# Kernel optimization log

Measured on AMD Instinct MI355X. Metric: run time of the kernel, lower is better.

Reference implementation:

```python
import jax
import jax.numpy as jnp
from jax import lax
import numpy as np

D_MODEL = 1024
BATCH = 4
SEQ = 4096
DEPTH = 1

HG_HEADS = 8
HG_DK = 128
HG_DV = 128
HG_WIDTH = HG_HEADS * HG_DK
HG_VWIDTH = HG_HEADS * HG_DV
HG_CHUNK = 64
NSA_HEADS = 16
NSA_KV = 4
NSA_GROUP = NSA_HEADS // NSA_KV
NSA_DH = 64
NSA_WIDTH = NSA_HEADS * NSA_DH
NSA_KVW = NSA_KV * NSA_DH
CMP_LEN = 32
CMP_STRIDE = 16
CMP_HIDDEN = 256
SEL_BLOCK = 64
SEL_TOPK = 16
WINDOW = 512
Q_BLOCK = 64
ROPE_THETA = 500000.0
ROPE_DIM = NSA_DH // 4
D_FF = 4 * D_MODEL
PLE_DIM = 256
EPS = 1e-6
NEG = -1e30

IN_SIZES = [HG_WIDTH, HG_WIDTH, HG_VWIDTH, HG_VWIDTH,
            NSA_WIDTH, 6 * NSA_KVW, 3 * NSA_HEADS,
            D_MODEL, D_MODEL]
N_IN = int(sum(IN_SIZES))
SPLIT_POINTS = [int(v) for v in np.cumsum(IN_SIZES)[:-1]]


def rms_norm(x, w):
    xf = x.astype(jnp.float32)
    y = xf * lax.rsqrt(jnp.mean(xf * xf, axis=-1, keepdims=True) + EPS)
    return y.astype(x.dtype) * w


def masked_softmax(s, mask):
    s = jnp.where(mask, s.astype(jnp.float32), NEG)
    pr = jax.nn.softmax(s, axis=-1)
    return jnp.where(mask, pr, 0.0)


def rope_tables(T):
    half = ROPE_DIM // 2
    inv = jnp.asarray(ROPE_THETA ** (-np.arange(half) * 2.0 / ROPE_DIM), jnp.float32)
    ang = jnp.arange(T, dtype=jnp.float32)[:, None] * inv[None, :]
    return jnp.cos(ang), jnp.sin(ang)


def apply_partial_rope(x, cos, sin):
    half = ROPE_DIM // 2
    extra = x.ndim - 3
    shp = (cos.shape[0],) + (1,) * extra + (half,)
    c = cos.reshape(shp).astype(x.dtype)
    s = sin.reshape(shp).astype(x.dtype)
    x1 = x[..., :half]
    x2 = x[..., half:ROPE_DIM]
    rest = x[..., ROPE_DIM:]
    return jnp.concatenate([x1 * c - x2 * s, x2 * c + x1 * s, rest], axis=-1)


def hgrn2_mixer(q, f_pre, i_in, g, lb, gnorm_w):
    B, T, _ = q.shape
    n = T // HG_CHUNK
    f32 = jnp.float32
    qf = jax.nn.silu(q.astype(f32)) * (HG_DK ** -0.5)
    forget = lb + (1.0 - lb) * jax.nn.sigmoid(f_pre.astype(f32))
    k = 1.0 - forget
    logf = jnp.log(forget)

    def heads(t, d):
        return t.reshape(B, n, HG_CHUNK, HG_HEADS, d).transpose(1, 0, 3, 2, 4)

    qc, kc, lc = heads(qf, HG_DK), heads(k, HG_DK), heads(logf, HG_DK)
    vc = heads(i_in.astype(f32), HG_DV)
    causal = jnp.tril(jnp.ones((HG_CHUNK, HG_CHUNK), dtype=bool))

    def step(S, inp):
        qj, kj, vj, lj = inp
        b = jnp.cumsum(lj, axis=2)
        o_inter = jnp.einsum('bhtk,bhkv->bhtv', qj * jnp.exp(b), S)
        rel = b[:, :, :, None, :] - b[:, :, None, :, :]
        decay = jnp.exp(jnp.where(causal[:, :, None], rel, -jnp.inf))
        A = jnp.einsum('bhtk,bhsk,bhtsk->bhts', qj, kj, decay)
        o = o_inter + jnp.einsum('bhts,bhsv->bhtv', A, vj)
        b_last = b[:, :, -1:, :]
        S = jnp.exp(b_last[:, :, 0, :, None]) * S + jnp.einsum(
            'bhsk,bhsv->bhkv', kj * jnp.exp(b_last - b), vj)
        return S, o

    S0 = jnp.zeros((B, HG_HEADS, HG_DK, HG_DV), f32)
    _, o = lax.scan(step, S0, (qc, kc, vc, lc))
    o = o.transpose(1, 0, 3, 2, 4).reshape(B, T, HG_HEADS, HG_DV)
    gh = g.astype(f32).reshape(B, T, HG_HEADS, HG_DV)
    o = rms_norm(o, gnorm_w.astype(f32)) * jax.nn.silu(gh)
    return o.reshape(B, T, HG_VWIDTH).astype(q.dtype)


def nsa_mixer(q, kc, vc, ks, vs, kw, vw, gates, pe_k, pe_v, wk1, wk2, wv1, wv2):
    B, T, _ = q.shape
    G, R, Dh = NSA_KV, NSA_GROUP, NSA_DH
    scale = Dh ** -0.5
    cos, sin = rope_tables(T)
    q = q.reshape(B, T, G, R, Dh) * scale
    q_rot = apply_partial_rope(q, cos, sin)
    kvh = lambda t: t.reshape(B, T, G, Dh)
    ks = apply_partial_rope(kvh(ks), cos, sin)
    kw = apply_partial_rope(kvh(kw), cos, sin)

    n_cmp = (T - CMP_LEN) // CMP_STRIDE + 1
    blk_idx = np.arange(n_cmp)[:, None] * CMP_STRIDE + np.arange(CMP_LEN)[None, :]
    cmp_end = blk_idx[:, -1]

    def compress(t, pe, w1, w2):
        blocks = kvh(t)[:, blk_idx] + pe[:, None, :]
        flat = blocks.transpose(0, 1, 3, 2, 4).reshape(B, n_cmp, G, CMP_LEN * Dh)
        out = jax.nn.gelu(flat @ w1) @ w2
        return out.transpose(0, 2, 1, 3)

    k_cmp = compress(kc, pe_k, wk1, wk2)
    v_cmp = compress(vc, pe_v, wv1, wv2)

    n_sel = T // SEL_BLOCK
    top = min(SEL_TOPK, n_sel)
    sel_start = np.arange(n_sel) * SEL_BLOCK
    overlap = jnp.asarray(((blk_idx[:, :1] < sel_start[None, :] + SEL_BLOCK)
                           & (cmp_end[:, None] >= sel_start[None, :])).astype(np.float32))
    ks_blocks = ks.transpose(0, 2, 1, 3).reshape(B, G, n_sel, SEL_BLOCK * Dh)
    vs_blocks = kvh(vs).transpose(0, 2, 1, 3).reshape(B, G, n_sel, SEL_BLOCK * Dh)
    sel_ids = jnp.arange(n_sel)

    pad = ((0, 0), (0, 0), (WINDOW, 0), (0, 0))
    kw_pad = jnp.pad(kw.transpose(0, 2, 1, 3), pad)
    vw_pad = jnp.pad(kvh(vw).transpose(0, 2, 1, 3), pad)

    q_all = q.transpose(0, 2, 3, 1, 4)
    qr_all = q_rot.transpose(0, 2, 3, 1, 4)

    def block(c):
        s0 = c * Q_BLOCK
        t_pos = s0 + jnp.arange(Q_BLOCK)
        qb = lax.dynamic_slice_in_dim(q_all, s0, Q_BLOCK, axis=3)
        qr = lax.dynamic_slice_in_dim(qr_all, s0, Q_BLOCK, axis=3)
        s = jnp.einsum('bgrqd,bgnd->bgrqn', qb, k_cmp)
        p_cmp = masked_softmax(s, cmp_end[None, :] <= t_pos[:, None])
        o_cmp = jnp.einsum('bgrqn,bgnd->bgrqd', p_cmp, v_cmp)
        imp = jnp.einsum('bgrqn,ns->bgqs', p_cmp, overlap)
        cur = t_pos // SEL_BLOCK
        forced = ((sel_ids[None, :] == 0) | (sel_ids[None, :] == cur[:, None])
                  | (sel_ids[None, :] == cur[:, None] - 1))
        causal_blk = sel_ids[None, :] * SEL_BLOCK <= t_pos[:, None]
        imp = jnp.where(forced, jnp.inf, imp)
        imp = jnp.where(causal_blk, imp, -jnp.inf)
        _, idx = lax.top_k(imp, top)
        flat_idx = idx.reshape(B, G, Q_BLOCK * top, 1)
        kg = jnp.take_along_axis(ks_blocks, flat_idx, axis=2).reshape(
            B, G, Q_BLOCK, top * SEL_BLOCK, Dh)
        vg = jnp.take_along_axis(vs_blocks, flat_idx, axis=2).reshape(
            B, G, Q_BLOCK, top * SEL_BLOCK, Dh)
        key_pos = (idx[..., None] * SEL_BLOCK + jnp.arange(SEL_BLOCK)).reshape(
            B, G, Q_BLOCK, top * SEL_BLOCK)
        m_sel = (key_pos <= t_pos[None, None, :, None])[:, :, None]
        s = jnp.einsum('bgrqd,bgqkd->bgrqk', qr, kg)
        o_sel = jnp.einsum('bgrqk,bgqkd->bgrqd', masked_softmax(s, m_sel), vg)
        kwb = lax.dynamic_slice_in_dim(kw_pad, s0, WINDOW + Q_BLOCK, axis=2)
        vwb = lax.dynamic_slice_in_dim(vw_pad, s0, WINDOW + Q_BLOCK, axis=2)
        wpos = s0 - WINDOW + jnp.arange(WINDOW + Q_BLOCK)
        diff = t_pos[:, None] - wpos[None, :]
        m_win = (diff >= 0) & (diff < WINDOW) & (wpos[None, :] >= 0)
        s = jnp.einsum('bgrqd,bgkd->bgrqk', qr, kwb)
        o_win = jnp.einsum('bgrqk,bgkd->bgrqd', masked_softmax(s, m_win), vwb)
        return o_cmp, o_sel, o_win

    o_cmp, o_sel, o_win = lax.map(block, jnp.arange(T // Q_BLOCK))
    to_bthd = lambda o: o.transpose(1, 0, 4, 2, 3, 5).reshape(B, T, NSA_HEADS, Dh)
    gt = jax.nn.sigmoid(gates.astype(jnp.float32)).reshape(B, T, 3, NSA_HEADS, 1)
    out = (gt[:, :, 0] * to_bthd(o_cmp) + gt[:, :, 1] * to_bthd(o_sel)
           + gt[:, :, 2] * to_bthd(o_win))
    return out.reshape(B, T, NSA_WIDTH).astype(q.dtype)


def setup_inputs(seed: int = 0) -> dict:
    key = jax.random.key(seed)
    k = jax.random.split(key, 24)
    f32 = jnp.float32
    nrm = lambda kk, shape, sc: jax.random.normal(kk, shape, f32) * sc
    gain = lambda kk, n: 1.0 + 0.05 * jax.random.normal(kk, (DEPTH, n), f32)
    return {
        "x": nrm(k[0], (BATCH, SEQ, D_MODEL), 1.0),
        "p": nrm(k[1], (DEPTH, BATCH, SEQ, PLE_DIM), 1.0),
        "w_in": nrm(k[2], (DEPTH, D_MODEL, N_IN), D_MODEL ** -0.5),
        "w_branch_a": nrm(k[3], (DEPTH, HG_VWIDTH, D_MODEL), HG_VWIDTH ** -0.5),
        "w_branch_b": nrm(k[4], (DEPTH, NSA_WIDTH, D_MODEL), NSA_WIDTH ** -0.5),
        "w_out": nrm(k[5], (DEPTH, D_MODEL, D_MODEL), D_MODEL ** -0.5),
        "norm_pre_mix": gain(k[6], D_MODEL),
        "norm_post_mix": gain(k[7], D_MODEL),
        "norm_pre_mlp": gain(k[8], D_MODEL),
        "norm_post_mlp": gain(k[9], D_MODEL),
        "hg_lb_logits": nrm(k[10], (DEPTH + 1, HG_WIDTH), 0.5),
        "hg_gnorm": gain(k[11], HG_DV),
        "cmp_pe_k": nrm(k[12], (DEPTH, CMP_LEN, NSA_DH), 0.1),
        "cmp_pe_v": nrm(k[13], (DEPTH, CMP_LEN, NSA_DH), 0.1),
        "cmp_wk1": nrm(k[14], (DEPTH, CMP_LEN * NSA_DH, CMP_HIDDEN), (CMP_LEN * NSA_DH) ** -0.5),
        "cmp_wk2": nrm(k[15], (DEPTH, CMP_HIDDEN, NSA_DH), CMP_HIDDEN ** -0.5),
        "cmp_wv1": nrm(k[16], (DEPTH, CMP_LEN * NSA_DH, CMP_HIDDEN), (CMP_LEN * NSA_DH) ** -0.5),
        "cmp_wv2": nrm(k[17], (DEPTH, CMP_HIDDEN, NSA_DH), CMP_HIDDEN ** -0.5),
        "w_up": nrm(k[18], (DEPTH, D_MODEL, D_FF), D_MODEL ** -0.5),
        "w_down": nrm(k[19], (DEPTH, D_FF, D_MODEL), D_FF ** -0.5),
        "w_ple": nrm(k[20], (DEPTH, PLE_DIM, D_MODEL), PLE_DIM ** -0.5),
        "w_ple_gate": nrm(k[21], (DEPTH, D_MODEL, D_MODEL), D_MODEL ** -0.5),
# ... rest of the reference not shown
```

## Files before the change

### kernel.hip

```cpp
#include <hip/hip_runtime.h>
#include <hip/hip_cooperative_groups.h>
#include <cstdio>
#include <cstdint>
namespace cg = cooperative_groups;

#ifndef MEGA
#define MEGA 1
#endif
#ifndef PROBE_DUP
#define PROBE_DUP 0
#endif

typedef unsigned short u16;
typedef __attribute__((ext_vector_type(8))) short bf16x8;
typedef __attribute__((ext_vector_type(4))) float f32x4;
typedef __attribute__((ext_vector_type(4))) unsigned u32x4;
typedef __attribute__((ext_vector_type(2))) unsigned u32x2;

#define MFMA(a, b, c) __builtin_amdgcn_mfma_f32_16x16x32_bf16(a, b, c, 0, 0, 0)
#define MIB ((size_t)1 << 20)

#define OFF_U       (0 * MIB)
#define OFF_YB0     (0 * MIB)
#define OFF_WA_T    (16 * MIB)
// ... 225 lines not shown
__device__ __forceinline__ void phase_prep(const Params& P, char* smem) {
  const int tid = tid_(), lane = tid & 63, wave = tid >> 6;
  char* ws = P.ws;
  float* sf = (float*)smem;
  {
    u16* U = (u16*)(ws + OFF_U);
    for (int un = bid_(); un < 2048; un += gridDim.x) {
      const int row0 = un * 8 + wave * 2;
      float4 v[2][4];
      float ss[2] = {0.f, 0.f};
#pragma unroll
      for (int rr = 0; rr < 2; ++rr)
#pragma unroll
        for (int j = 0; j < 4; ++j) v[rr][j] = *(const float4*)(P.x + (long)(row0 + rr) * 1024 + j * 256 + lane * 4);
#pragma unroll
      for (int rr = 0; rr < 2; ++rr) {
#pragma unroll
        for (int j = 0; j < 4; ++j)
          ss[rr] += v[rr][j].x * v[rr][j].x + v[rr][j].y * v[rr][j].y + v[rr][j].z * v[rr][j].z + v[rr][j].w * v[rr][j].w;
#pragma unroll
        for (int o = 32; o >= 1; o >>= 1) ss[rr] += SHX(ss[rr], o);
        const float r = rsqrtf(ss[rr] * (1.f / 1024.f) + 1e-6f);
#pragma unroll
        for (int j = 0; j < 4; ++j) {
          const float4 w = *(const float4*)(P.n_pre_mix + j * 256 + lane * 4);
          u32x2 o2 = {pack2(v[rr][j].x * r * w.x, v[rr][j].y * r * w.y), pack2(v[rr][j].z * r * w.z, v[rr][j].w * r * w.w)};
          *(u32x2*)(U + (long)(row0 + rr) * 1024 + j * 256 + lane * 4) = o2;
        }
      }
    }
  }
  {
    u16* WT = (u16*)(ws + OFF_WIN_T);
    for (int t = bid_(); t < 140 * 16; t += gridDim.x) {
      const int nt = t >> 4, kt = t & 15;
      const int nr0 = nt * 64;
      int oc0, valid;
      if (nr0 < 6656) { oc0 = nr0; valid = 64; }
      else if (nr0 < 8704) { oc0 = nr0 + 48; valid = 64; }
      else if (nr0 == 8704) { oc0 = 6656; valid = 48; }
      else { oc0 = 0; valid = 0; }
      transpose_tile(P.w_in, 8752, oc0, valid, kt * 64, WT, 1024, nr0, sf);
    }
    for (int t = bid_(); t < 128; t += gridDim.x) transpose_job(P.wk1, 256, 2048, (u16*)(ws + OFF_WK1T), t, sf);
    for (int t = bid_(); t < 128; t += gridDim.x) transpose_job(P.wv1, 256, 2048, (u16*)(ws + OFF_WV1T), t, sf);
    for (int t = bid_(); t < 4; t += gridDim.x) transpose_job(P.wk2, 64, 256, (u16*)(ws + OFF_WK2T), t, sf);
    for (int t = bid_(); t < 4; t += gridDim.x) transpose_job(P.wv2, 64, 256, (u16*)(ws + OFF_WV2T), t, sf);
  }
  {
    float2* RT = (float2*)(ws + OFF_ROPE);
    for (int un = bid_(); un < 128; un += gridDim.x) {
      const int idx = un * 256 + tid;
      const int t = idx >> 3, j = idx & 7;
      const float inv = (j == 0) ? 1.0f : (j == 1) ? 0.1939227432012558f : (j == 2) ? 0.03760603070259094f
                      : (j == 3) ? 0.007292664609849453f : (j == 4) ? 0.0014142135623842478f
                      : (j == 5) ? 0.00027424818836152554f : (j == 6) ? 5.3182957344688475e-05f : 1.0313385246263351e-05f;
      const float ang = (float)t * inv;
      const double ad = (double)ang;
      const double kq = rint(ad * 0.15915494309189535);
      const float rr = (float)(ad - kq * 6.283185307179586);
      float sn, cs;
      sincosf(rr, &sn, &cs);
      RT[idx] = make_float2(cs, sn);
    }
  }
  {
    float* B1P = (float*)(ws + OFF_BIAS1P);
// ... 8 lines not shown
        const float pv = pe[k];
        const float4 w = *(const float4*)(w1 + (long)k * 256 + lane * 4);
        a.x += pv * w.x; a.y += pv * w.y; a.z += pv * w.z; a.w += pv * w.w;
      }
      __syncthreads();
      *(float4*)&sf[wave * 256 + lane * 4] = a;
      __syncthreads();
      B1P[un * 256 + tid] = sf[tid] + sf[256 + tid] + sf[512 + tid] + sf[768 + tid];
      __syncthreads();
    }
  }
  {
    float* LB = (float*)(ws + OFF_LB);
    for (int un = bid_(); un < 4; un += gridDim.x) {
      const int c = un * 256 + tid;
      const float l0 = P.lb_logits[c], l1 = P.lb_logits[1024 + c];
      LB[c] = 1.f / (1.f + expf(l1 - l0));
    }
  }
}

__device__ __forceinline__ void phase_late_weights(const Params& P, char* smem) {
  char* ws = P.ws;
  float* sf = (float*)smem;
  for (int t = bid_(); t < 256; t += gridDim.x) transpose_job(P.w_a, 1024, 1024, (u16*)(ws + OFF_WA_T), t, sf);
  for (int t = bid_(); t < 256; t += gridDim.x) transpose_job(P.w_b, 1024, 1024, (u16*)(ws + OFF_WB_T), t, sf);
  for (int t = bid_(); t < 256; t += gridDim.x) transpose_job(P.w_out, 1024, 1024, (u16*)(ws + OFF_WOUT_T), t, sf);
  for (int t = bid_(); t < 256; t += gridDim.x) transpose_job(P.w_pg, 1024, 1024, (u16*)(ws + OFF_WPG_T), t, sf);
  for (int t = bid_(); t < 1024; t += gridDim.x) transpose_job(P.w_up, 4096, 1024, (u16*)(ws + OFF_WUP_T), t, sf);
  for (int t = bid_(); t < 1024; t += gridDim.x) transpose_job(P.w_down, 1024, 4096, (u16*)(ws + OFF_WDOWN_T), t, sf);
  for (int t = bid_(); t < 64; t += gridDim.x) transpose_job(P.w_ple, 1024, 256, (u16*)(ws + OFF_WPLE_T), t, sf);
}

__device__ __forceinline__ void gemm_tile_wide(const u16* __restrict__ A, long lda, int m0, const u16* __restrict__ Bt, long ldb, int n0, int K,
                                               f32x4 (&acc)[4][8], u16* sA) {
  const int tid = tid_(), lane = tid & 63, wave = tid >> 6;
  const int l15 = lane & 15, G = lane >> 4;
  const int wm = wave >> 1, wn = wave & 1;
  const int lr = tid >> 3, ch = tid & 7;
  u16* sB = sA + 128 * 80;
  const char* Ab = (const char*)A;
  const char* Bb = (const char*)Bt;
  unsigned oa[4], ob[8];
#pragma unroll
  for (int i = 0; i < 4; ++i) oa[i] = (unsigned)(((long)(m0 + lr + 32 * i) * lda + ch * 8) * 2);
#pragma unroll
  for (int i = 0; i < 8; ++i) ob[i] = (unsigned)(((long)(n0 + lr + 32 * i) * ldb + ch * 8) * 2);
  u32x4 ra[4], rb[8];
#pragma unroll
  for (int i = 0; i < 4; ++i) ra[i] = *(const u32x4*)(Ab + oa[i]);
#pragma unroll
  for (int i = 0; i < 8; ++i) rb[i] = *(const u32x4*)(Bb + ob[i]);
  const int nk = K >> 6;
  for (int kt = 0; kt < nk; ++kt) {
#pragma unroll
    for (int i = 0; i < 4; ++i) *(u32x4*)&sA[(lr + 32 * i) * 80 + ch * 8] = ra[i];
#pragma unroll
    for (int i = 0; i < 8; ++i) *(u32x4*)&sB[(lr + 32 * i) * 80 + ch * 8] = rb[i];
    __syncthreads();
    {
      const int kn = (kt + 1 < nk) ? kt + 1 : kt;
      const char* Ak = Ab + (size_t)kn * 128;
      const char* Bk = Bb + (size_t)kn * 128;
#pragma unroll
      for (int i = 0; i < 4; ++i) ra[i] = *(const u32x4*)(Ak + oa[i]);
#pragma unroll
      for (int i = 0; i < 8; ++i) rb[i] = *(const u32x4*)(Bk + ob[i]);
    }
#pragma unroll
    for (int ks = 0; ks < 2; ++ks) {
      bf16x8 af[4];
#pragma unroll
      for (int i = 0; i < 4; ++i) af[i] = ld8(&sA[(wm * 64 + 16 * i + l15) * 80 + ks * 32 + G * 8]);
#pragma unroll
      for (int jh = 0; jh < 2; ++jh) {
        bf16x8 bfr[4];
#pragma unroll
        for (int j = 0; j < 4; ++j) bfr[j] = ld8(&sB[(wn * 128 + 64 * jh + 16 * j + l15) * 80 + ks * 32 + G * 8]);
#pragma unroll
        for (int i = 0; i < 4; ++i)
#pragma unroll
          for (int j = 0; j < 4; ++j) acc[i][4 * jh + j] = MFMA(af[i], bfr[j], acc[i][4 * jh + j]);
      }
    }
    __syncthreads();
  }
}


__device__ __forceinline__ void phase_inproj_wide(const Params& P, int half, char* smem) {
  char* ws = P.ws;
  u16* sA = (u16*)smem;
  const u16* U = (const u16*)(ws + OFF_U) + (long)half * 8192 * 1024;
  const u16* WT = (const u16*)(ws + OFF_WIN_T);
  u16* QF = (u16*)(ws + OFF_QF);
  _Float16* LOGF = (_Float16*)(ws + OFF_LOGF);
  u16* HVT = (u16*)(ws + OFF_HVT);
  u16* SG = (u16*)(ws + OFF_SG) + (long)half * 8192 * 1024;
  u16* NQ = (u16*)(ws + OFF_NQ) + (long)half * 8192 * 1024;
  u16* NQR = (u16*)(ws + OFF_NQR);
  u16* KV = (u16*)(ws + OFF_KV);
  u16* VST = (u16*)(ws + OFF_VST);
  u16* VWT = (u16*)(ws + OFF_VWT);
  u16* GATES = (u16*)P.out + (long)half * 8192 * 2048;
  float* NGATE = (float*)(ws + OFF_NGATE) + (long)half * 8192 * 48;
  const float2* RT = (const float2*)(ws + OFF_ROPE);
  const float* LB = (const float*)(ws + OFF_LB);
  for (int t = bid_(); t < 64 * 32; t += gridDim.x) {
    const int ntw = t >> 6, mt = t & 63;
    const int m0 = mt * 128, n0 = ntw * 256;
    const int nt = n0 >> 7;
    f32x4 acc[4][8];
#pragma unroll
    for (int i = 0; i < 4; ++i)
#pragma unroll
      for (int j = 0; j < 8; ++j) acc[i][j] = (f32x4){0.f, 0.f, 0.f, 0.f};
    gemm_tile_wide(U, 1024, m0, WT, 1024, n0, 1024, acc, sA);
    u16* sT = sA;
    u16* dbase = nullptr;
    int dstride = 1024, dcol = 0;
    bool staged = true;
    if (nt < 8) { dbase = QF; dcol = n0; }
    else if (nt < 16) { dbase = (u16*)LOGF; dcol = n0 - 1024; }
    else if (nt < 24) staged = false;
    else if (nt < 32) { dbase = SG; dcol = n0 - 3072; }
    else if (nt < 40) { dbase = NQ; dcol = n0 - 4096; }
    else if (nt < 52) {
      const int sub0 = (n0 - 5120) >> 8;
      if (sub0 == 3 || sub0 == 5) staged = false;
      else { dbase = KV; dcol = (sub0 == 0) ? 0 : (sub0 == 1) ? 256 : (sub0 == 2) ? 512 : 768; }
    } else if (nt < 68) { dbase = GATES; dstride = 2048; dcol = n0 - 6656; }
    else staged = false;
    EPI_VARS
#pragma unroll
    for (int i = 0; i < 4; ++i) {
      const int rbase = m0 + wm * 64 + 16 * i + G * 4;
#pragma unroll
      for (int j = 0; j < 8; ++j) {
        const int col = n0 + wn * 128 + 16 * j + l15;
        const f32x4 a = acc[i][j];
        if (nt < 8) {
#pragma unroll
          for (int e = 0; e < 4; ++e) sT[(wm * 64 + 16 * i + G * 4 + e) * 264 + wn * 128 + 16 * j + l15] = f2bf(siluf(a[e]) * 0.08838834764831845f);
        } else if (nt < 16) {
          const int c = col - 1024;
          const float lbv = LB[c];
#pragma unroll
          for (int e = 0; e < 4; ++e) {
            const float f = lbv + (1.f - lbv) * sigm(a[e]);
            sT[(wm * 64 + 16 * i + G * 4 + e) * 264 + wn * 128 + 16 * j + l15] = __builtin_bit_cast(u16, (_Float16)logf(f));
          }
        } else if (nt < 24) {
          const int c = col - 2048;
          const int h = c >> 7, dv = c & 127;
          const int bl = rbase >> 12, tt = rbase & 4095;
          const int cidx = tt >> 6, s = tt & 63;
          const unsigned uo = ((unsigned)(((bl * 8 + h) * 64 + cidx) * 128 + dv) * 64u + (unsigned)s) * 2u;
          u32x2 o2 = {pack2(a[0], a[1]), pack2(a[2], a[3])};
          *(u32x2*)((char*)HVT + uo) = o2;
        } else if (nt < 32) {
          const int c = col - 3072;
#pragma unroll
          for (int e = 0; e < 4; ++e) sT[(wm * 64 + 16 * i + G * 4 + e) * 264 + wn * 128 + 16 * j + l15] = f2bf(siluf(a[e]));
        } else if (nt < 40) {
          const int c = col - 4096;
#pragma unroll
          for (int e = 0; e < 4; ++e) {
            const float v = a[e] * 0.18033688011112042f;
            sT[(wm * 64 + 16 * i + G * 4 + e) * 264 + wn * 128 + 16 * j + l15] = f2bf(v);
            if ((j & 3) == 0) {
              const float pr = SHX(v, 8);
              const int tt = (rbase + e) & 4095;
              const float2 cs = RT[tt * 8 + (l15 & 7)];
              const float o = (l15 < 8) ? (v * cs.x - pr * cs.y) : (v * cs.x + pr * cs.y);
              NQR[(long)(rbase + e) * 256 + (c >> 6) * 16 + l15] = f2bf(o);
            }
          }
        } else if (nt < 52) {
          const int c = col - 5120;
          const int sub = c >> 8, cc = c & 255;
          if (sub == 0 || sub == 1) {
#pragma unroll
            for (int e = 0; e < 4; ++e) sT[(wm * 64 + 16 * i + G * 4 + e) * 264 + wn * 128 + 16 * j + l15] = f2bf(a[e]);
          } else if (sub == 2 || sub == 4) {
            const int dst = (sub == 2) ? 512 : 768;
#pragma unroll
            for (int e = 0; e < 4; ++e) {
              float v = a[e];
              if ((j & 3) == 0) {
                const float pr = SHX(v, 8);
                const int tt = (rbase + e) & 4095;
                const float2 cs = RT[tt * 8 + (l15 & 7)];
                v = (l15 < 8) ? (v * cs.x - pr * cs.y) : (v * cs.x + pr * cs.y);
              }
              sT[(wm * 64 + 16 * i + G * 4 + e) * 264 + wn * 128 + 16 * j + l15] = f2bf(v);
            }
          } else {
            u16* VT = (sub == 3) ? VST : VWT;
            const int g = cc >> 6, d = cc & 63;
            const int bl = rbase >> 12, tt = rbase & 4095;
            u32x2 o2 = {pack2(a[0], a[1]), pack2(a[2], a[3])};
            *(u32x2*)((char*)VT + ((unsigned)((bl * 4 + g) * 64 + d) * 4096u + (unsigned)tt) * 2u) = o2;
          }
        } else if (nt < 68) {
          const int c = col - 6656;
#pragma unroll
          for (int e = 0; e < 4; ++e) sT[(wm * 64 + 16 * i + G * 4 + e) * 264 + wn * 128 + 16 * j + l15] = f2bf(sigm(a[e]));
        } else {
          const int c = col - 8704;
          if (c < 48) {
#pragma unroll
            for (int e = 0; e < 4; ++e) NGATE[(long)(rbase + e) * 48 + c] = sigm(a[e]);
          }
        }
      }
    }
    if (staged) {
      __syncthreads();
      const int tc = tid_();
#pragma unroll
      for (int k16 = 0; k16 < 16; ++k16) {
        const int id = tc + 256 * k16;
        const int row = id >> 5, cch = (id & 31) * 8;
        *(u32x4*)(dbase + (long)(m0 + row) * dstride + dcol + cch) = *(const u32x4*)&sT[row * 264 + cch];
      }
      __syncthreads();
    }
  }
}


__device__ __forceinline__ void phase_inproj_narrow(const Params& P, int half, char* smem) {
  char* ws = P.ws;
  u16* sA = (u16*)smem;
  u16* sB = sA + 128 * 80;
  const u16* U = (const u16*)(ws + OFF_U) + (long)half * 8192 * 1024;
  const u16* WT = (const u16*)(ws + OFF_WIN_T);
  u16* QF = (u16*)(ws + OFF_QF);
  _Float16* LOGF = (_Float16*)(ws + OFF_LOGF);
  u16* HVT = (u16*)(ws + OFF_HVT);
  u16* SG = (u16*)(ws + OFF_SG) + (long)half * 8192 * 1024;
  u16* NQ = (u16*)(ws + OFF_NQ) + (long)half * 8192 * 1024;
  u16* NQR = (u16*)(ws + OFF_NQR);
  u16* KV = (u16*)(ws + OFF_KV);
  u16* VST = (u16*)(ws + OFF_VST);
  u16* VWT = (u16*)(ws + OFF_VWT);
  u16* GATES = (u16*)P.out + (long)half * 8192 * 2048;
  float* NGATE = (float*)(ws + OFF_NGATE) + (long)half * 8192 * 48;
  const float2* RT = (const float2*)(ws + OFF_ROPE);
  const float* LB = (const float*)(ws + OFF_LB);
  EPI_VARS
  for (int t = bid_(); t < 64 * 5; t += gridDim.x) {
    const int nt = 64 + (t >> 6), mt = t & 63;
    const int m0 = mt * 128, n0 = nt * 128;
    f32x4 acc[4][4];
    zero_acc(acc);
    gemm_tile<0, 2>(U, 1024, m0, 8192, WT, 1024, n0, 8832, 1024, 0, acc, sA, sB);
    u16* sT = sA;
    u16* dbase = nullptr;
    int dstride = 1024, dcol = 0;
    bool staged = true;
    if (nt < 8) { dbase = QF; dcol = n0; }
    else if (nt < 16) { dbase = (u16*)LOGF; dcol = n0 - 1024; }
    else if (nt < 24) staged = false;
    else if (nt < 32) { dbase = SG; dcol = n0 - 3072; }
    else if (nt < 40) { dbase = NQ; dcol = n0 - 4096; }
    else if (nt < 52) {
      const int c0 = n0 - 5120, sub0 = c0 >> 8;
      if (sub0 == 3 || sub0 == 5) staged = false;
      else { dbase = KV; dcol = ((sub0 == 0) ? 0 : (sub0 == 1) ? 256 : (sub0 == 2) ? 512 : 768) + (c0 & 255); }
    } else if (nt < 68) { dbase = GATES; dstride = 2048; dcol = n0 - 6656; }
    else staged = false;
#pragma unroll
    for (int i = 0; i < 4; ++i) {
      const int rbase = m0 + wm * 64 + 16 * i + G * 4;
#pragma unroll
      for (int j = 0; j < 4; ++j) {
        const int col = n0 + wn * 64 + 16 * j + l15;
        const f32x4 a = acc[i][j];
        if (nt < 8) {
#pragma unroll
          for (int e = 0; e < 4; ++e) sT[(wm * 64 + 16 * i + G * 4 + e) * 136 + wn * 64 + 16 * j + l15] = f2bf(siluf(a[e]) * 0.08838834764831845f);
        } else if (nt < 16) {
          const int c = col - 1024;
          const float lbv = LB[c];
#pragma unroll
// ... 417 lines not shown
#define MFMA32(a, b, c) __builtin_amdgcn_mfma_f32_32x32x16_bf16((a), (b), (c), 0, 0, 0)
template <int MODE, bool EDGE>
__device__ __forceinline__ void nsa_block(const u16* sK, const u16* sV, int jb, int qb, int q, bool blk_ok,
                                          const bf16x8 (&qf)[4], f32x16 (&O)[2], float& m, float& l, int r31, int h) {
  const int lane = h * 32 + r31;
  f32x16 s[2];
#pragma unroll
  for (int kt2 = 0; kt2 < 2; ++kt2) {
#pragma unroll
    for (int e = 0; e < 16; ++e) s[kt2][e] = 0.f;
#pragma unroll
    for (int ks = 0; ks < 4; ++ks) s[kt2] = MFMA32(ld8(&sK[(32 * kt2 + r31) * 72 + 16 * ks + 8 * h]), qf[ks], s[kt2]);
  }
  float smax = -1e30f;
  if (EDGE) {
#pragma unroll
    for (int kt2 = 0; kt2 < 2; ++kt2)
#pragma unroll
      for (int e = 0; e < 16; ++e) {
        const int k = 32 * kt2 + (e & 3) + 8 * (e >> 2) + 4 * h;
        const bool a = blk_ok && ((jb == qb) ? (k <= q) : (k > q));
        if (!a) s[kt2][e] = -1e30f;
        smax = fmaxf(smax, s[kt2][e]);
      }
  } else {
#pragma unroll
    for (int kt2 = 0; kt2 < 2; ++kt2)
#pragma unroll
      for (int e = 0; e < 16; ++e) smax = fmaxf(smax, s[kt2][e]);
    if (MODE == 2 && !blk_ok) smax = -1e30f;
  }
  smax = fmaxf(smax, SHX(smax, 32));
  const float mn = fmaxf(m, smax);
  const float alpha = EX2(m - mn);
  m = mn;
  const float mref = (!EDGE && MODE == 2 && !blk_ok) ? 1e30f : mn;
  float ls = 0.f;
#pragma unroll
  for (int kt2 = 0; kt2 < 2; ++kt2)
#pragma unroll
    for (int e = 0; e < 16; ++e) {
      const float sv = s[kt2][e];
      float pv;
      if (EDGE) pv = (sv > -1e29f) ? EX2(sv - mn) : 0.f;
      else pv = EX2(sv - mref);
      s[kt2][e] = pv;
      ls += pv;
    }
  l = l * alpha + ls;
  O[0] *= alpha;
  O[1] *= alpha;
#pragma unroll
  for (int kt2 = 0; kt2 < 2; ++kt2)
#pragma unroll
    for (int st = 0; st < 2; ++st) {
      const bf16x8 pf = mk8(pack2(s[kt2][8 * st + 0], s[kt2][8 * st + 1]), pack2(s[kt2][8 * st + 2], s[kt2][8 * st + 3]),
                            pack2(s[kt2][8 * st + 4], s[kt2][8 * st + 5]), pack2(s[kt2][8 * st + 6], s[kt2][8 * st + 7]));
#pragma unroll
      for (int dt2 = 0; dt2 < 2; ++dt2) {
        const u16* vrow = &sV[(32 * dt2 + r31) * 72 + 32 * kt2 + 16 * st + 4 * h];
        const u32x2 v0 = *(const u32x2*)vrow;
        const u32x2 v1 = *(const u32x2*)(vrow + 8);
        O[dt2] = MFMA32(mk8(v0[0], v0[1], v1[0], v1[1]), pf, O[dt2]);
      }
    }
}

template <int MODE>
__device__ __forceinline__ void nsa_branch(const u16* kbase, const u16* vbase, int jb0, int jb1, int qb, int q,
                                           uint32_t mlo, uint32_t mhi, const bf16x8 (&qf)[4], const float* ngbase, int rowbase, int gidx,
                                           u16* sYl, u16* sm, float pscale = 1.f) {
  const int tid = tid_();
  const int lane = tid & 63;
  const int r31 = lane & 31, h = lane >> 5;
  const int srow = tid >> 3, sch = (tid & 7) * 8;
  f32x16 O[2];
#pragma unroll
  for (int e = 0; e < 16; ++e) { O[0][e] = 0.f; O[1][e] = 0.f; }
  float m = -1e30f, l = 0.f;
  u32x4 kr[2], vr[2];
  const unsigned koff = (unsigned)((srow * 1024 + sch) * 2);
  const unsigned voff = (unsigned)((srow * 4096 + sch) * 2);
  {
    const char* kb = (const char*)kbase + (size_t)jb0 * 131072;
// ... 245 lines not shown
    }
    blo |= SHXU(blo, 16); blo |= SHXU(blo, 32);
    bhi |= SHXU(bhi, 16); bhi |= SHXU(bhi, 32);
    mlo = blo; mhi = bhi;
  }
  {
    const int hh = (lane >> 4) & 1, h5 = lane >> 5;
    const int head = 4 * g + 2 * hp + hh;
    bf16x8 qf[4];
    qf[0] = *(const bf16x8*)((const char*)NQR + ((unsigned)rl * 512u + (unsigned)((head * 16 + 8 * h5) * 2)));
#pragma unroll
    for (int ks = 1; ks < 4; ++ks) qf[ks] = *(const bf16x8*)(NQc + (qoff + (unsigned)((head * 64 + 16 * ks + 8 * h5) * 2)));
    const int head0 = 4 * g + 2 * hp;
    const u16* kbs = KV + (long)bl * 4096 * 1024 + 512 + g * 64;
    const u16* vbs = VST + (long)(bl * 4 + g) * 64 * 4096;
    nsa_branch<2>(kbs, vbs, 0, qb, qb, q, mlo, mhi, qf, (const float*)(ws + OFF_NGATE), half * 8192 + bl * 4096 + qb * 64, 16 + head0, sYl, sm);
    const u16* kbw = KV + (long)bl * 4096 * 1024 + 768 + g * 64;
    const u16* vbw = VWT + (long)(bl * 4 + g) * 64 * 4096;
    const int jw0 = (qb >= 8) ? qb - 8 : 0;
    nsa_branch<3>(kbw, vbw, jw0, qb, qb, q, mlo, mhi, qf, (const float*)(ws + OFF_NGATE), half * 8192 + bl * 4096 + qb * 64, 32 + head0, sYl, sm);
    const int tid2 = tid_();
    const int l2 = tid2 & 63, hh2 = (l2 >> 4) & 1, hg2 = l2 >> 5;
    const unsigned yoff = (unsigned)(bl * 4096 + qb * 64 + 16 * (tid2 >> 6) + (tid2 & 15)) * 2048u;
    const u16* yrow = sYl + (((tid2 >> 6) * 2 + hh2) * 16 + (tid2 & 15)) * 64;
#pragma unroll
    for (int dt2 = 0; dt2 < 2; ++dt2)
#pragma unroll
      for (int m4 = 0; m4 < 4; ++m4) {
        const int d0 = 32 * dt2 + 8 * m4 + 4 * hg2;
        *(u32x2*)((char*)YB + (yoff + (unsigned)(((head0 + hh2) * 64 + d0) * 2))) = *(const u32x2*)(yrow + d0);
      }
  }
}

__device__ __forceinline__ void phase_branch_merge(const Params& P, char* smem) {
  char* ws = P.ws;
  u16* sA = (u16*)smem;
  const u16* YA = (const u16*)(ws + OFF_SG);
  const u16* GATES = (const u16*)P.out;
  u16* MERGED = (u16*)(ws + OFF_MERGED);
  for (int t = bid_(); t < 512; t += gridDim.x) {
    const int nt = t >> 7, mt = t & 127;
    const int m0 = mt * 128, n0 = nt * 256;
    const u16* YBp = (m0 < 8192) ? (const u16*)(ws + OFF_YB0) : ((const u16*)(ws + OFF_YB1) - (long)8192 * 1024);
    f32x4 acc[4][8];
#pragma unroll
    for (int i = 0; i < 4; ++i)
#pragma unroll
      for (int j = 0; j < 8; ++j) acc[i][j] = (f32x4){0.f, 0.f, 0.f, 0.f};
    gemm_tile_wide(YA, 1024, m0, (const u16*)(ws + OFF_WA_T), 1024, n0, 1024, acc, sA);
    {
      EPI_VARS
#pragma unroll
      for (int i = 0; i < 4; ++i)
#pragma unroll
        for (int j = 0; j < 8; ++j) {
          const int col = n0 + wn * 128 + 16 * j + l15;
#pragma unroll
          for (int e = 0; e < 4; ++e) {
            const unsigned go = ((unsigned)(m0 + wm * 64 + 16 * i + G * 4 + e) * 2048u + (unsigned)col) * 2u;
            acc[i][j][e] *= bf2f(*(const u16*)((const char*)GATES + go)) * __builtin_amdgcn_rcpf(bf2f(*(const u16*)((const char*)GATES + (go + 2048u))));
          }
        }
    }
    gemm_tile_wide(YBp, 1024, m0, (const u16*)(ws + OFF_WB_T), 1024, n0, 1024, acc, sA);
    {
// ... 219 lines not shown

__device__ __forceinline__ void xcd_barrier(const XcdBarrier& b) {
    asm volatile("s_waitcnt vmcnt(0)" ::: "memory");
    __syncthreads();
    if (tid_() == 0) {
        unsigned* bar = b.bar;
        __builtin_amdgcn_s_waitcnt(0);
        unsigned nloc = b.st[0], nx = b.st[1];
        if (nloc == 0u) { xcd_barrier_complete(bar, b.x, nloc, nx); b.st[0] = nloc; b.st[1] = nx; }
        const unsigned old = xb_add(&bar[XB_XSUB(b.x)], 1u);
        const unsigned gen = old / nloc;
        if (old + 1u == (gen + 1u) * nloc) {
            __builtin_amdgcn_fence(__ATOMIC_RELEASE, "agent");
            asm volatile("s_waitcnt vmcnt(0)" ::: "memory");
            const unsigned og = xb_add(&bar[XB_TOP], 1u);
            const unsigned tg = og / nx;
            if (og + 1u == (tg + 1u) * nx) xb_add(&bar[XB_TOPGEN], 1u);
            else XB_SPIN(xb_ld(&bar[XB_TOPGEN]) == tg, bar);
            __builtin_amdgcn_fence(__ATOMIC_ACQUIRE, "agent");
            xb_add(&bar[XB_XGEN(b.x)], 1u);
            asm volatile("s_waitcnt vmcnt(0)" ::: "memory");
        } else {
            XB_SPIN(xb_ld(&bar[XB_XGEN(b.x)]) == gen, bar);
            __builtin_amdgcn_fence(__ATOMIC_ACQUIRE, "agent");
            asm volatile("s_waitcnt vmcnt(0)" ::: "memory");
        }
    }
    __syncthreads();
}

#define OFF_BAR (252 * MIB)
#define GSYNC() do { XcdBarrier xb_; xb_.bar = (unsigned*)(P.ws + OFF_BAR); xb_.x = xb_xcc_id(); xb_.st = (volatile LAS unsigned*)&xb_words; xcd_barrier(xb_); } while (0)
__global__ void __launch_bounds__(256, 2) k_mega(Params P) {
  __shared__ __attribute__((aligned(16))) char smem[67584];
  char* ws = P.ws;
  __shared__ uint4 xb_words;
  if (tid_() == 0) xb_words = make_uint4(0u, 0u, 0u, 0u);
  __syncthreads();
  (void)xcd_barrier_post((unsigned*)(ws + OFF_BAR), (volatile LAS unsigned*)&xb_words);
  phase_prep(P, smem);
  GSYNC();
#pragma unroll 1
  for (int half = 0; half < 2; ++half) {
    phase_inproj_wide(P, half, smem);
    phase_inproj_narrow(P, half, smem);
    GSYNC();
#if PROBE_DUP == 1
    phase_inproj_wide(P, half, smem);
    phase_inproj_narrow(P, half, smem);
    GSYNC();
#endif
    if ((int)gridDim.x > 128) {
      const int b2 = bid_();
      if (b2 < 64) cmp_gemm1_tile(P, b2, smem);
      else for (int u = b2 - 64; u < 1024; u += (int)gridDim.x - 64) hgrn_intra_unit(P, u, smem);
    } else {
      for (int t = bid_(); t < 64; t += gridDim.x) cmp_gemm1_tile(P, t, smem);
      for (int u = bid_(); u < 1024; u += gridDim.x) hgrn_intra_unit(P, u, smem);
    }
    GSYNC();
    for (int t = bid_(); t < 32; t += gridDim.x) cmp_gemm2_tile(P, t, smem);
    hgrn_scan(P);
    if (half == 1) phase_late_weights(P, smem);
    GSYNC();
#if PROBE_DUP == 2
    for (int u = bid_(); u < 1024; u += gridDim.x) nsa_unit(P, half, u, smem);
    GSYNC();
#endif
    for (int u = bid_(); u < 1024; u += gridDim.x) nsa_unit(P, half, u, smem);
    for (int u = bid_(); u < 1024; u += gridDim.x) hgrn_out_unit(P, half, u, smem);
    GSYNC();
  }
  phase_branch_merge(P, smem);
  GSYNC();
#if PROBE_DUP == 3
  phase_branch_merge(P, smem);
  GSYNC();
  phase_gemm<2>((const u16*)(ws + OFF_MERGED), 1024, (const u16*)(ws + OFF_WOUT_T), 1024, ws + OFF_Z1, smem);
  GSYNC();
#endif
  phase_gemm_wide<2>((const u16*)(ws + OFF_MERGED), 1024, (const u16*)(ws + OFF_WOUT_T), 1024, (u16*)(ws + OFF_Z1), smem);
  GSYNC();
// ... 74 lines not shown
```

Measured before the change: 1.964 ms.

## Unify input projection onto narrow 128-col tiles and skip redundant softmax rescales

Drops the wide 128x256 input-projection GEMM path and runs all 69 column tiles through the former narrow 128x128 path, shrinks shared memory, and trims the w_in transpose job count. In the NSA attention inner loop, the online-softmax rescale of l and O is now done only when the running max rises by more than a threshold, checked with a wave ballot. This saves exp and multiply work per block, at the cost of unnormalized values above 1 and less B-operand reuse in the projection GEMM.

```diff
diff --git a/kernel.hip b/kernel.hip
--- a/kernel.hip
+++ b/kernel.hip
@@ -281,7 +281,7 @@
   }
   {
     u16* WT = (u16*)(ws + OFF_WIN_T);
-    for (int t = bid_(); t < 140 * 16; t += gridDim.x) {
+    for (int t = bid_(); t < 138 * 16; t += gridDim.x) {
       const int nt = t >> 4, kt = t & 15;
       const int nr0 = nt * 64;
       int oc0, valid;
@@ -356,205 +356,7 @@
   for (int t = bid_(); t < 64; t += gridDim.x) transpose_job(P.w_ple, 1024, 256, (u16*)(ws + OFF_WPLE_T), t, sf);
 }
 
-__device__ __forceinline__ void gemm_tile_wide(const u16* __restrict__ A, long lda, int m0, const u16* __restrict__ Bt, long ldb, int n0, int K,
-                                               f32x4 (&acc)[4][8], u16* sA) {
-  const int tid = tid_(), lane = tid & 63, wave = tid >> 6;
-  const int l15 = lane & 15, G = lane >> 4;
-  const int wm = wave >> 1, wn = wave & 1;
-  const int lr = tid >> 3, ch = tid & 7;
-  u16* sB = sA + 128 * 80;
-  const char* Ab = (const char*)A;
-  const char* Bb = (const char*)Bt;
-  unsigned oa[4], ob[8];
-#pragma unroll
-  for (int i = 0; i < 4; ++i) oa[i] = (unsigned)(((long)(m0 + lr + 32 * i) * lda + ch * 8) * 2);
-#pragma unroll
-  for (int i = 0; i < 8; ++i) ob[i] = (unsigned)(((long)(n0 + lr + 32 * i) * ldb + ch * 8) * 2);
-  u32x4 ra[4], rb[8];
-#pragma unroll
-  for (int i = 0; i < 4; ++i) ra[i] = *(const u32x4*)(Ab + oa[i]);
-#pragma unroll
-  for (int i = 0; i < 8; ++i) rb[i] = *(const u32x4*)(Bb + ob[i]);
-  const int nk = K >> 6;
-  for (int kt = 0; kt < nk; ++kt) {
-#pragma unroll
-    for (int i = 0; i < 4; ++i) *(u32x4*)&sA[(lr + 32 * i) * 80 + ch * 8] = ra[i];
-#pragma unroll
-    for (int i = 0; i < 8; ++i) *(u32x4*)&sB[(lr + 32 * i) * 80 + ch * 8] = rb[i];
-    __syncthreads();
-    {
-      const int kn = (kt + 1 < nk) ? kt + 1 : kt;
-      const char* Ak = Ab + (size_t)kn * 128;
-      const char* Bk = Bb + (size_t)kn * 128;
-#pragma unroll
-      for (int i = 0; i < 4; ++i) ra[i] = *(const u32x4*)(Ak + oa[i]);
-#pragma unroll
-      for (int i = 0; i < 8; ++i) rb[i] = *(const u32x4*)(Bk + ob[i]);
-    }
-#pragma unroll
-    for (int ks = 0; ks < 2; ++ks) {
-      bf16x8 af[4];
-#pragma unroll
-      for (int i = 0; i < 4; ++i) af[i] = ld8(&sA[(wm * 64 + 16 * i + l15) * 80 + ks * 32 + G * 8]);
-#pragma unroll
-      for (int jh = 0; jh < 2; ++jh) {
-        bf16x8 bfr[4];
-#pragma unroll
-        for (int j = 0; j < 4; ++j) bfr[j] = ld8(&sB[(wn * 128 + 64 * jh + 16 * j + l15) * 80 + ks * 32 + G * 8]);
-#pragma unroll
-        for (int i = 0; i < 4; ++i)
-#pragma unroll
-          for (int j = 0; j < 4; ++j) acc[i][4 * jh + j] = MFMA(af[i], bfr[j], acc[i][4 * jh + j]);
-      }
-    }
-    __syncthreads();
-  }
-}
-
-
-__device__ __forceinline__ void phase_inproj_wide(const Params& P, int half, char* smem) {
-  char* ws = P.ws;
-  u16* sA = (u16*)smem;
-  const u16* U = (const u16*)(ws + OFF_U) + (long)half * 8192 * 1024;
-  const u16* WT = (const u16*)(ws + OFF_WIN_T);
-  u16* QF = (u16*)(ws + OFF_QF);
-  _Float16* LOGF = (_Float16*)(ws + OFF_LOGF);
-  u16* HVT = (u16*)(ws + OFF_HVT);
-  u16* SG = (u16*)(ws + OFF_SG) + (long)half * 8192 * 1024;
-  u16* NQ = (u16*)(ws + OFF_NQ) + (long)half * 8192 * 1024;
-  u16* NQR = (u16*)(ws + OFF_NQR);
-  u16* KV = (u16*)(ws + OFF_KV);
-  u16* VST = (u16*)(ws + OFF_VST);
-  u16* VWT = (u16*)(ws + OFF_VWT);
-  u16* GATES = (u16*)P.out + (long)half * 8192 * 2048;
-  float* NGATE = (float*)(ws + OFF_NGATE) + (long)half * 8192 * 48;
-  const float2* RT = (const float2*)(ws + OFF_ROPE);
-  const float* LB = (const float*)(ws + OFF_LB);
-  for (int t = bid_(); t < 64 * 32; t += gridDim.x) {
-    const int ntw = t >> 6, mt = t & 63;
-    const int m0 = mt * 128, n0 = ntw * 256;
-    const int nt = n0 >> 7;
-    f32x4 acc[4][8];
-#pragma unroll
-    for (int i = 0; i < 4; ++i)
-#pragma unroll
-      for (int j = 0; j < 8; ++j) acc[i][j] = (f32x4){0.f, 0.f, 0.f, 0.f};
-    gemm_tile_wide(U, 1024, m0, WT, 1024, n0, 1024, acc, sA);
-    u16* sT = sA;
-    u16* dbase = nullptr;
-    int dstride = 1024, dcol = 0;
-    bool staged = true;
-    if (nt < 8) { dbase = QF; dcol = n0; }
-    else if (nt < 16) { dbase = (u16*)LOGF; dcol = n0 - 1024; }
-    else if (nt < 24) staged = false;
-    else if (nt < 32) { dbase = SG; dcol = n0 - 3072; }
-    else if (nt < 40) { dbase = NQ; dcol = n0 - 4096; }
-    else if (nt < 52) {
-      const int sub0 = (n0 - 5120) >> 8;
-      if (sub0 == 3 || sub0 == 5) staged = false;
-      else { dbase = KV; dcol = (sub0 == 0) ? 0 : (sub0 == 1) ? 256 : (sub0 == 2) ? 512 : 768; }
-    } else if (nt < 68) { dbase = GATES; dstride = 2048; dcol = n0 - 6656; }
-    else staged = false;
-    EPI_VARS
-#pragma unroll
-    for (int i = 0; i < 4; ++i) {
-      const int rbase = m0 + wm * 64 + 16 * i + G * 4;
-#pragma unroll
-      for (int j = 0; j < 8; ++j) {
-        const int col = n0 + wn * 128 + 16 * j + l15;
-        const f32x4 a = acc[i][j];
-        if (nt < 8) {
-#pragma unroll
-          for (int e = 0; e < 4; ++e) sT[(wm * 64 + 16 * i + G * 4 + e) * 264 + wn * 128 + 16 * j + l15] = f2bf(siluf(a[e]) * 0.08838834764831845f);
-        } else if (nt < 16) {
-          const int c = col - 1024;
-          const float lbv = LB[c];
-#pragma unroll
-          for (int e = 0; e < 4; ++e) {
-            const float f = lbv + (1.f - lbv) * sigm(a[e]);
-            sT[(wm * 64 + 16 * i + G * 4 + e) * 264 + wn * 128 + 16 * j + l15] = __builtin_bit_cast(u16, (_Float16)logf(f));
-          }
-        } else if (nt < 24) {
-          const int c = col - 2048;
-          const int h = c >> 7, dv = c & 127;
-          const int bl = rbase >> 12, tt = rbase & 4095;
-          const int cidx = tt >> 6, s = tt & 63;
-          const unsigned uo = ((unsigned)(((bl * 8 + h) * 64 + cidx) * 128 + dv) * 64u + (unsigned)s) * 2u;
-          u32x2 o2 = {pack2(a[0], a[1]), pack2(a[2], a[3])};
-          *(u32x2*)((char*)HVT + uo) = o2;
-        } else if (nt < 32) {
-          const int c = col - 3072;
-#pragma unroll
-          for (int e = 0; e < 4; ++e) sT[(wm * 64 + 16 * i + G * 4 + e) * 264 + wn * 128 + 16 * j + l15] = f2bf(siluf(a[e]));
-        } else if (nt < 40) {
-          const int c = col - 4096;
-#pragma unroll
-          for (int e = 0; e < 4; ++e) {
-            const float v = a[e] * 0.18033688011112042f;
-            sT[(wm * 64 + 16 * i + G * 4 + e) * 264 + wn * 128 + 16 * j + l15] = f2bf(v);
-            if ((j & 3) == 0) {
-              const float pr = SHX(v, 8);
-              const int tt = (rbase + e) & 4095;
-              const float2 cs = RT[tt * 8 + (l15 & 7)];
-              const float o = (l15 < 8) ? (v * cs.x - pr * cs.y) : (v * cs.x + pr * cs.y);
-              NQR[(long)(rbase + e) * 256 + (c >> 6) * 16 + l15] = f2bf(o);
-            }
-          }
-        } else if (nt < 52) {
-          const int c = col - 5120;
-          const int sub = c >> 8, cc = c & 255;
-          if (sub == 0 || sub == 1) {
-#pragma unroll
-            for (int e = 0; e < 4; ++e) sT[(wm * 64 + 16 * i + G * 4 + e) * 264 + wn * 128 + 16 * j + l15] = f2bf(a[e]);
-          } else if (sub == 2 || sub == 4) {
-            const int dst = (sub == 2) ? 512 : 768;
-#pragma unroll
-            for (int e = 0; e < 4; ++e) {
-              float v = a[e];
-              if ((j & 3) == 0) {
-                const float pr = SHX(v, 8);
-                const int tt = (rbase + e) & 4095;
-                const float2 cs = RT[tt * 8 + (l15 & 7)];
-                v = (l15 < 8) ? (v * cs.x - pr * cs.y) : (v * cs.x + pr * cs.y);
-              }
-              sT[(wm * 64 + 16 * i + G * 4 + e) * 264 + wn * 128 + 16 * j + l15] = f2bf(v);
-            }
-          } else {
-            u16* VT = (sub == 3) ? VST : VWT;
-            const int g = cc >> 6, d = cc & 63;
-            const int bl = rbase >> 12, tt = rbase & 4095;
-            u32x2 o2 = {pack2(a[0], a[1]), pack2(a[2], a[3])};
-            *(u32x2*)((char*)VT + ((unsigned)((bl * 4 + g) * 64 + d) * 4096u + (unsigned)tt) * 2u) = o2;
-          }
-        } else if (nt < 68) {
-          const int c = col - 6656;
-#pragma unroll
-          for (int e = 0; e < 4; ++e) sT[(wm * 64 + 16 * i + G * 4 + e) * 264 + wn * 128 + 16 * j + l15] = f2bf(sigm(a[e]));
-        } else {
-          const int c = col - 8704;
-          if (c < 48) {
-#pragma unroll
-            for (int e = 0; e < 4; ++e) NGATE[(long)(rbase + e) * 48 + c] = sigm(a[e]);
-          }
-        }
-      }
-    }
-    if (staged) {
-      __syncthreads();
-      const int tc = tid_();
-#pragma unroll
-      for (int k16 = 0; k16 < 16; ++k16) {
-        const int id = tc + 256 * k16;
-        const int row = id >> 5, cch = (id & 31) * 8;
-        *(u32x4*)(dbase + (long)(m0 + row) * dstride + dcol + cch) = *(const u32x4*)&sT[row * 264 + cch];
-      }
-      __syncthreads();
-    }
-  }
-}
-
-
-__device__ __forceinline__ void phase_inproj_narrow(const Params& P, int half, char* smem) {
+__device__ __forceinline__ void phase_inproj(const Params& P, int half, char* smem) {
   char* ws = P.ws;
   u16* sA = (u16*)smem;
   u16* sB = sA + 128 * 80;
@@ -574,8 +376,8 @@
   const float2* RT = (const float2*)(ws + OFF_ROPE);
   const float* LB = (const float*)(ws + OFF_LB);
   EPI_VARS
-  for (int t = bid_(); t < 64 * 5; t += gridDim.x) {
-    const int nt = 64 + (t >> 6), mt = t & 63;
+  for (int t = bid_(); t < 64 * 69; t += gridDim.x) {
+    const int nt = t >> 6, mt = t & 63;
     const int m0 = mt * 128, n0 = nt * 128;
     f32x4 acc[4][4];
     zero_acc(acc);
@@ -1059,9 +861,15 @@
   }
   smax = fmaxf(smax, SHX(smax, 32));
   const float mn = fmaxf(m, smax);
-  const float alpha = EX2(m - mn);
-  m = mn;
-  const float mref = (!EDGE && MODE == 2 && !blk_ok) ? 1e30f : mn;
+  const bool need = (mn - m) > 8.f;
+  if (__builtin_amdgcn_ballot_w64(need) != 0ull) {
+    const float alpha = need ? EX2(m - mn) : 1.f;
+    m = need ? mn : m;
+    l *= alpha;
+    O[0] *= alpha;
+    O[1] *= alpha;
+  }
+  const float mref = (!EDGE && MODE == 2 && !blk_ok) ? 1e30f : m;
   float ls = 0.f;
 #pragma unroll
   for (int kt2 = 0; kt2 < 2; ++kt2)
@@ -1069,14 +877,12 @@
     for (int e = 0; e < 16; ++e) {
       const float sv = s[kt2][e];
       float pv;
-      if (EDGE) pv = (sv > -1e29f) ? EX2(sv - mn) : 0.f;
+      if (EDGE) pv = (sv > -1e29f) ? EX2(sv - m) : 0.f;
       else pv = EX2(sv - mref);
       s[kt2][e] = pv;
       ls += pv;
     }
-  l = l * alpha + ls;
-  O[0] *= alpha;
-  O[1] *= alpha;
+  l += ls;
 #pragma unroll
   for (int kt2 = 0; kt2 < 2; ++kt2)
 #pragma unroll
@@ -1388,6 +1194,62 @@
       }
   }
 }
+
+__device__ __forceinline__ void gemm_tile_wide(const u16* __restrict__ A, long lda, int m0, const u16* __restrict__ Bt, long ldb, int n0, int K,
+                                               f32x4 (&acc)[4][8], u16* sA) {
+  const int tid = tid_(), lane = tid & 63, wave = tid >> 6;
+  const int l15 = lane & 15, G = lane >> 4;
+  const int wm = wave >> 1, wn = wave & 1;
+  const int lr = tid >> 3, ch = tid & 7;
+  u16* sB = sA + 128 * 80;
+  const char* Ab = (const char*)A;
+  const char* Bb = (const char*)Bt;
+  unsigned oa[4], ob[8];
+#pragma unroll
+  for (int i = 0; i < 4; ++i) oa[i] = (unsigned)(((long)(m0 + lr + 32 * i) * lda + ch * 8) * 2);
+#pragma unroll
+  for (int i = 0; i < 8; ++i) ob[i] = (unsigned)(((long)(n0 + lr + 32 * i) * ldb + ch * 8) * 2);
+  u32x4 ra[4], rb[8];
+#pragma unroll
+  for (int i = 0; i < 4; ++i) ra[i] = *(const u32x4*)(Ab + oa[i]);
+#pragma unroll
+  for (int i = 0; i < 8; ++i) rb[i] = *(const u32x4*)(Bb + ob[i]);
+  const int nk = K >> 6;
+  for (int kt = 0; kt < nk; ++kt) {
+#pragma unroll
+    for (int i = 0; i < 4; ++i) *(u32x4*)&sA[(lr + 32 * i) * 80 + ch * 8] = ra[i];
+#pragma unroll
+    for (int i = 0; i < 8; ++i) *(u32x4*)&sB[(lr + 32 * i) * 80 + ch * 8] = rb[i];
+    __syncthreads();
+    {
+      const int kn = (kt + 1 < nk) ? kt + 1 : kt;
+      const char* Ak = Ab + (size_t)kn * 128;
+      const char* Bk = Bb + (size_t)kn * 128;
+#pragma unroll
+      for (int i = 0; i < 4; ++i) ra[i] = *(const u32x4*)(Ak + oa[i]);
+#pragma unroll
+      for (int i = 0; i < 8; ++i) rb[i] = *(const u32x4*)(Bk + ob[i]);
+    }
+#pragma unroll
+    for (int ks = 0; ks < 2; ++ks) {
+      bf16x8 af[4];
+#pragma unroll
+      for (int i = 0; i < 4; ++i) af[i] = ld8(&sA[(wm * 64 + 16 * i + l15) * 80 + ks * 32 + G * 8]);
+#pragma unroll
+      for (int jh = 0; jh < 2; ++jh) {
+        bf16x8 bfr[4];
+#pragma unroll
+        for (int j = 0; j < 4; ++j) bfr[j] = ld8(&sB[(wn * 128 + 64 * jh + 16 * j + l15) * 80 + ks * 32 + G * 8]);
+#pragma unroll
+        for (int i = 0; i < 4; ++i)
+#pragma unroll
+          for (int j = 0; j < 4; ++j) acc[i][4 * jh + j] = MFMA(af[i], bfr[j], acc[i][4 * jh + j]);
+      }
+    }
+    __syncthreads();
+  }
+}
+
 
 __device__ __forceinline__ void phase_branch_merge(const Params& P, char* smem) {
   char* ws = P.ws;
@@ -1673,7 +1535,7 @@
 #define OFF_BAR (252 * MIB)
 #define GSYNC() do { XcdBarrier xb_; xb_.bar = (unsigned*)(P.ws + OFF_BAR); xb_.x = xb_xcc_id(); xb_.st = (volatile LAS unsigned*)&xb_words; xcd_barrier(xb_); } while (0)
 __global__ void __launch_bounds__(256, 2) k_mega(Params P) {
-  __shared__ __attribute__((aligned(16))) char smem[67584];
+  __shared__ __attribute__((aligned(16))) char smem[61440];
   char* ws = P.ws;
   __shared__ uint4 xb_words;
   if (tid_() == 0) xb_words = make_uint4(0u, 0u, 0u, 0u);
@@ -1683,12 +1545,10 @@
   GSYNC();
 #pragma unroll 1
   for (int half = 0; half < 2; ++half) {
-    phase_inproj_wide(P, half, smem);
-    phase_inproj_narrow(P, half, smem);
+    phase_inproj(P, half, smem);
     GSYNC();
 #if PROBE_DUP == 1
-    phase_inproj_wide(P, half, smem);
-    phase_inproj_narrow(P, half, smem);
+    phase_inproj(P, half, smem);
     GSYNC();
 #endif
     if ((int)gridDim.x > 128) {
```

New measurement: 1.943 ms. Within noise of the previous version (-1.1%).
